# Optimization experiments

Hardware: AMD Instinct MI355X
Metric: run time of the kernel (lower is better)

## Reference

```python
"""Hybrid parallel-head-group backbone for a flow-matching generator over latent tokens.

Two trunk layers. Each layer: adaLN-modulated RMSNorm, then ONE combined input projection
whose columns are split among three parallel token mixers that read the same normalised input:
  A) grouped-query attention (8 q heads, 2 kv heads, head_dim 64) with per-head RMS-normalised
     q/k and 2-D axial rotary positions on latent tokens, bidirectional, swept in 128-query blocks;
     latent queries attend in one softmax to all latent keys plus all context keys;
  B) chunked spatial-gating MLP (gMLP SGU): u * (W_s norm(v) + b) with full 128x128 W_s per head group;
  C) multi-scale centred mean pooling (windows 2/4/8/16) minus identity, per-group linear, per-channel scale.
Mixer outputs are concatenated and passed through ONE output projection, gated residual add,
then an adaLN-modulated SwiGLU FFN with gated residual add. Context tokens go through the same
weights, modulated by c_ctx, and read only context tokens. Final RMSNorm on the latent stream.

Inputs: x (BATCH, SEQ, D_MODEL), c (BATCH, D_MODEL), ctx (BATCH, CTX_LEN, D_MODEL), c_ctx (D_MODEL,),
plus per-layer parameters stacked on a leading DEPTH axis.
Output: (BATCH, SEQ, D_MODEL) latent stream.
"""
import jax, jax.numpy as jnp
from jax import lax

D_MODEL = 1024
BATCH = 8
SEQ = 2048
DEPTH = 2

GRID_W = 64
CTX_LEN = 256
EPS = 1e-6

HEAD_DIM = 64
N_HEADS = D_MODEL // (2 * HEAD_DIM)
N_KV_HEADS = max(1, N_HEADS // 4)
Q_PER_KV = N_HEADS // N_KV_HEADS
ATTN_W = N_HEADS * HEAD_DIM
KV_W = N_KV_HEADS * HEAD_DIM
Q_BLOCK = 128
ROPE_THETA = 10000.0
ROPE_PAIRS_PER_AXIS = HEAD_DIM // 4
ATTN_SCALE = HEAD_DIM ** -0.5

CHUNK = 128
SGU_W = D_MODEL // 4
SGU_GROUPS = 4
SGU_GROUP_W = SGU_W // SGU_GROUPS

POOL_WINDOWS = (2, 4, 8, 16)
POOL_W = D_MODEL // 4
POOL_GROUPS = len(POOL_WINDOWS)
POOL_GROUP_W = POOL_W // POOL_GROUPS

MIX_W = ATTN_W + SGU_W + POOL_W
O_Q = 0
O_K = O_Q + ATTN_W
O_V = O_K + KV_W
O_G = O_V + KV_W
O_P = O_G + 2 * SGU_W
IN_W = O_P + POOL_W

D_FF = -(-8 * D_MODEL // (3 * 256)) * 256


def rms_norm(x, g):
    xf = x.astype(jnp.float32)
    y = xf * lax.rsqrt(jnp.mean(xf * xf, axis=-1, keepdims=True) + EPS)
    return (y * g.astype(jnp.float32)).astype(x.dtype)


def modulate(x, g, shift, scale):
    return rms_norm(x, g) * (1 + scale[:, None, :]) + shift[:, None, :]


def axial_rope(n_tokens):
    rows_count = n_tokens // GRID_W
    rows = jnp.repeat(jnp.arange(rows_count, dtype=jnp.float32), GRID_W)
    cols = jnp.tile(jnp.arange(GRID_W, dtype=jnp.float32), rows_count)
    inv = ROPE_THETA ** (-jnp.arange(ROPE_PAIRS_PER_AXIS, dtype=jnp.float32) / ROPE_PAIRS_PER_AXIS)
    ang = jnp.concatenate([rows[:, None] * inv, cols[:, None] * inv], axis=-1)
    return jnp.cos(ang), jnp.sin(ang)


def apply_rope(x, cos, sin):
    xf = x.astype(jnp.float32)
    x1, x2 = xf[..., : HEAD_DIM // 2], xf[..., HEAD_DIM // 2:]
    c = cos[None, :, None, :]
    s = sin[None, :, None, :]
    return jnp.concatenate([x1 * c - x2 * s, x2 * c + x1 * s], axis=-1).astype(x.dtype)


def q_heads(zq, q_norm):
    B, N = zq.shape[:2]
    return rms_norm(zq.reshape(B, N, N_HEADS, HEAD_DIM), q_norm)


def kv_heads(zk, zv, k_norm):
    B, N = zk.shape[:2]
    k = rms_norm(zk.reshape(B, N, N_KV_HEADS, HEAD_DIM), k_norm)
    v = zv.reshape(B, N, N_KV_HEADS, HEAD_DIM)
    return k, v


def latent_attention(q, k, v, k_ctx, v_ctx):
    B, S = q.shape[:2]
    L = k_ctx.shape[1]
    nb = S // Q_BLOCK
    qb = q.reshape(B, nb, Q_BLOCK, N_KV_HEADS, Q_PER_KV, HEAD_DIM).transpose(1, 0, 2, 3, 4, 5)

    def one_block(qblk):
        s_ctx = jnp.einsum('bqkgd,bskd->bkgqs', qblk, k_ctx).astype(jnp.float32)
        s_lat = jnp.einsum('bqkgd,bskd->bkgqs', qblk, k).astype(jnp.float32)
        s = jnp.concatenate([s_ctx, s_lat], axis=-1) * ATTN_SCALE
        p = jax.nn.softmax(s, axis=-1).astype(v.dtype)
        return (jnp.einsum('bkgqs,bskd->bqkgd', p[..., :L], v_ctx)
                + jnp.einsum('bkgqs,bskd->bqkgd', p[..., L:], v))

    o = lax.map(one_block, qb)
    return o.transpose(1, 0, 2, 3, 4, 5).reshape(B, S, ATTN_W)


def context_attention(q, k, v):
    B, L = q.shape[:2]
    qg = q.reshape(B, L, N_KV_HEADS, Q_PER_KV, HEAD_DIM)
    s = jnp.einsum('bqkgd,bskd->bkgqs', qg, k).astype(jnp.float32) * ATTN_SCALE
    p = jax.nn.softmax(s, axis=-1).astype(v.dtype)
    return jnp.einsum('bkgqs,bskd->bqkgd', p, v).reshape(B, L, ATTN_W)


def spatial_gating(zg, sgu_norm, w_s, b_s):
    B, N = zg.shape[:2]
    z = jax.nn.gelu(zg)
    u, v = z[..., :SGU_W], z[..., SGU_W:]
    v = rms_norm(v, sgu_norm).reshape(B, N // CHUNK, CHUNK, SGU_GROUPS, SGU_GROUP_W)
    mixed = jnp.einsum('hpq,bnqhc->bnphc', w_s, v) + b_s.T[:, :, None]
    return u * mixed.reshape(B, N, SGU_W)


def multiscale_pool(p, pool_w, pool_scale):
    B, N = p.shape[:2]
    pf = p.reshape(B, N, POOL_GROUPS, POOL_GROUP_W).astype(jnp.float32)
    cs = jnp.concatenate([jnp.zeros((B, 1, POOL_GROUPS, POOL_GROUP_W), jnp.float32),
                          jnp.cumsum(pf, axis=1)], axis=1)
    t = jnp.arange(N)
    means = []
    for g, w in enumerate(POOL_WINDOWS):
        lo = jnp.clip(t - w // 2, 0, N)
        hi = jnp.clip(t - w // 2 + w, 0, N)
        win_sum = cs[:, hi, g] - cs[:, lo, g]
        means.append(win_sum / (hi - lo).astype(jnp.float32)[None, :, None])
    d = (jnp.stack(means, axis=2) - pf).astype(p.dtype)
    out = jnp.einsum('bngc,gcd->bngd', d, pool_w).reshape(B, N, POOL_W)
    return out * pool_scale


def swiglu(h, w_gate, w_up, w_down):
    return (jax.nn.silu(h @ w_gate) * (h @ w_up)) @ w_down


def setup_inputs(seed: int = 0) -> dict:
    key = jax.random.key(seed)
    ks = jax.random.split(key, 24)
    f32 = jnp.float32

    def nrm(k, shape, s):
        return jax.random.normal(k, shape, f32) * s

    return {
        "x": nrm(ks[0], (BATCH, SEQ, D_MODEL), 1.0),
        "c": nrm(ks[1], (BATCH, D_MODEL), 1.0),
        "ctx": nrm(ks[2], (BATCH, CTX_LEN, D_MODEL), 1.0),
        "c_ctx": nrm(ks[3], (D_MODEL,), 1.0),
        "w_mod": nrm(ks[4], (DEPTH, D_MODEL, 6 * D_MODEL), 0.5 * D_MODEL ** -0.5),
        "b_mod": nrm(ks[5], (DEPTH, 6 * D_MODEL), 0.02),
        "norm1": 1.0 + nrm(ks[6], (DEPTH, D_MODEL), 0.02),
        "norm2": 1.0 + nrm(ks[7], (DEPTH, D_MODEL), 0.02),
        "w_in": nrm(ks[8], (DEPTH, D_MODEL, IN_W), D_MODEL ** -0.5),
        "q_norm": 1.0 + nrm(ks[9], (DEPTH, HEAD_DIM), 0.02),
        "k_norm": 1.0 + nrm(ks[10], (DEPTH, HEAD_DIM), 0.02),
        "sgu_norm": 1.0 + nrm(ks[11], (DEPTH, SGU_W), 0.02),
        "w_s": nrm(ks[12], (DEPTH, SGU_GROUPS, CHUNK, CHUNK), CHUNK ** -0.5),
        "b_s": 1.0 + nrm(ks[13], (DEPTH, SGU_GROUPS, CHUNK), 0.02),
        "pool_w": nrm(ks[14], (DEPTH, POOL_GROUPS, POOL_GROUP_W, POOL_GROUP_W), POOL_GROUP_W ** -0.5),
        "pool_scale": 1.0 + nrm(ks[15], (DEPTH, POOL_W), 0.02),
        "w_out": nrm(ks[16], (DEPTH, MIX_W, D_MODEL), MIX_W ** -0.5),
        "w_gate": nrm(ks[17], (DEPTH, D_MODEL, D_FF), D_MODEL ** -0.5),
        "w_up": nrm(ks[18], (DEPTH, D_MODEL, D_FF), D_MODEL ** -0.5),
        "w_down": nrm(ks[19], (DEPTH, D_FF, D_MODEL), D_FF ** -0.5),
        "final_norm": 1.0 + nrm(ks[20], (D_MODEL,), 0.02),
    }


def reference(x, c, ctx, c_ctx, w_mod, b_mod, norm1, norm2, w_in, q_norm, k_norm,
              sgu_norm, w_s, b_s, pool_w, pool_scale, w_out, w_gate, w_up, w_down,
              final_norm):
    cos, sin = axial_rope(x.shape[1])
    for l in range(DEPTH):
        last = l == DEPTH - 1
        mod = jax.nn.silu(c) @ w_mod[l] + b_mod[l]
        mod_c = jax.nn.silu(c_ctx)[None, :] @ w_mod[l] + b_mod[l]
        sh1, sc1, gt1, sh2, sc2, gt2 = jnp.split(mod, 6, axis=-1)
        csh1, csc1, cgt1, csh2, csc2, cgt2 = jnp.split(mod_c, 6, axis=-1)

        h = modulate(x, norm1[l], sh1, sc1)
        hc = modulate(ctx, norm1[l], csh1, csc1)
        z = h @ w_in[l]
        q = apply_rope(q_heads(z[..., O_Q:O_K], q_norm[l]), cos, sin)
        k, v = kv_heads(z[..., O_K:O_V], z[..., O_V:O_G], k_norm[l])
        k = apply_rope(k, cos, sin)

        if last:
            zc_kv = hc @ w_in[l][:, O_K:O_G]
            k_c, v_c = kv_heads(zc_kv[..., :KV_W], zc_kv[..., KV_W:], k_norm[l])
        else:
            zc = hc @ w_in[l]
            k_c, v_c = kv_heads(zc[..., O_K:O_V], zc[..., O_V:O_G], k_norm[l])

        attn = latent_attention(q, k, v, k_c, v_c)
        sgu = spatial_gating(z[..., O_G:O_P], sgu_norm[l], w_s[l], b_s[l])
        pool = multiscale_pool(z[..., O_P:], pool_w[l], pool_scale[l])
        mix = jnp.concatenate([attn, sgu, pool], axis=-1) @ w_out[l]

        if not last:
            q_c = q_heads(zc[..., O_Q:O_K], q_norm[l])
            attn_c = context_attention(q_c, k_c, v_c)
            sgu_c = spatial_gating(zc[..., O_G:O_P], sgu_norm[l], w_s[l], b_s[l])
            pool_c = multiscale_pool(zc[..., O_P:], pool_w[l], pool_scale[l])
            mix_c = jnp.concatenate([attn_c, sgu_c, pool_c], axis=-1) @ w_out[l]
            ctx = ctx + cgt1[:, None, :] * mix_c
            hc2 = modulate(ctx, norm2[l], csh2, csc2)
            ctx = ctx + cgt2[:, None, :] * swiglu(hc2, w_gate[l], w_up[l], w_down[l])

        x = x + gt1[:, None, :] * mix
        h2 = modulate(x, norm2[l], sh2, sc2)
        x = x + gt2[:, None, :] * swiglu(h2, w_gate[l], w_up[l], w_down[l])

    return rms_norm(x, final_norm)
```

## Files before the change

### kernel.hip

```cpp
#include <hip/hip_runtime.h>
#include <hip/hip_bf16.h>
#include <cstdio>
#include <cstdint>
#include <cmath>
namespace pg8 {
#define PG8_LAS __attribute__((address_space(3)))
typedef unsigned short bf16_t;
typedef short bf16x8 __attribute__((ext_vector_type(8)));
typedef float f32x4 __attribute__((ext_vector_type(4)));
typedef unsigned u32x4 __attribute__((ext_vector_type(4)));
constexpr int BM = 256, BK = 64, HALF = 128, HTB = HALF * BK * 2  , STAGE_BYTES = 8 * HTB, NXCD = 8, WGM = 8;

__host__ __device__ __forceinline__ int lds_byte(int r, int c) { const int st = (r >> 4) * 2 + (c >> 5), rr = r & 15, cc = c & 31, ob = rr * 64 + cc * 2; return st * 1024 + (ob ^ (((ob >> 9) & 1) << 5)); }
__host__ __device__ __forceinline__ void stage_rc(int b, int& R, int& C) { const int st = b / 1024, sb = b % 1024, swz = sb ^ (((sb >> 9) & 1) << 5); R = (st >> 1) * 16 + swz / 64; C = (st & 1) * 32 + (swz % 64) / 2; }
__host__ __device__ __forceinline__ int perm32(int rho) { const int n = rho >> 4, i = rho & 15; return 8 * (i >> 2) + 4 * n + (i & 3); }

struct Unit { int pm, pn, k0b, nt, slice; };
struct Gemm { const bf16_t* A; const bf16_t* Bt; int M, N, K; };

struct StaticOrder {
    static constexpr bool SPLIT = false;
    int nM, nN, nwg, G, c;
    __host__ __device__ void init(int M, int N, int G_, int c_) { nM = M / BM; nN = N / BM; nwg = nM * nN; G = G_; c = c_; }
    __host__ __device__ bool next(int i, Unit& u) const { const long L = (long)i * G + c; if (L >= nwg) return false; map((int)L, u); return true; }
// ... 509 lines not shown
  for(;t+1<NT;t+=2){
    STEP(pB0,pB1,pA0,pA1,t,(t+3<NT),(t+1<NT),(t+1<NT));       ENDW(t);   RESC(); ROT();
    STEP(pA0,pA1,pB0,pB1,t+1,(t+4<NT),(t+2<NT),(t+2<NT));     ENDW(t+1); RESC(); ROT();
  }
  STEP(pB0,pB1,pA0,pA1,NT-1,false,false,false); RESC();
  { float sacc=pB0[0]+pB0[1]; _Pragma("unroll") for(int r=2;r<16;++r)sacc+=pB0[r]; _Pragma("unroll") for(int r=0;r<16;++r)sacc+=pB1[r]; l_reg+=sacc;
    pw0=(u32x4){PKW(pB0,0),PKW(pB0,2),PKW(pB0,4),PKW(pB0,6)};pw1=(u32x4){PKW(pB0,8),PKW(pB0,10),PKW(pB0,12),PKW(pB0,14)};pw2=(u32x4){PKW(pB1,0),PKW(pB1,2),PKW(pB1,4),PKW(pB1,6)};pw3=(u32x4){PKW(pB1,8),PKW(pB1,10),PKW(pB1,12),PKW(pB1,14)};
    SBAR(); pv(o,vb0+sl_cur,PAF(0),PAF(1),PAF(2),PAF(3)); }
  #undef PKW
  #undef PAF
  #undef VFR
  #undef PIN
  #undef MX3
  #undef GAPA
  #undef GAPB
  #undef EX
  #undef VRD
  #undef KRD
  #undef STEP
  #undef ENDW
  {auto rr=__builtin_amdgcn_permlane32_swap(__float_as_uint(l_reg),__float_as_uint(l_reg),false,false);l_reg=__uint_as_float(rr[0])+__uint_as_float(rr[1]);}
  if(hi==0)wsf[32+r32]=l_reg;asm volatile("s_waitcnt lgkmcnt(0)":::"memory");
  float rli[16];
  #pragma unroll
  for(int r=0;r<16;++r)rli[r]=__builtin_amdgcn_rcpf(wsf[32+crow(r,hi)]);
  bf16*Ow=Ow0+(long)(wid*QBLK)*QP;
  { bf16*stg=(bf16*)(shm+LDS_OST)+wid*2048;
    #pragma unroll
    for(int r=0;r<16;++r){const int orow=crow(r,hi);
      #pragma unroll
      for(int d0=0;d0<2;++d0)stg[orow*64+d0*32+r32]=__float2bfloat16(o[d0][r]*rli[r]);}
    asm volatile("s_waitcnt lgkmcnt(0)":::"memory");
    #pragma unroll
    for(int i=0;i<4;++i){const int row=i*8+(lane>>3),ch=lane&7; const u32x4 v=*(const u32x4*)(stg+row*64+ch*8); ATTN_STORE16(Ow+(long)row*QP+ch*8,v);} }
  asm volatile("s_waitcnt lgkmcnt(0)\n\ts_barrier":::"memory");
  #undef DMA_K
  #undef DMA_V
  #undef CMASK
  #undef START
  #undef RESC
  #undef ROT
}
constexpr int ATTN_LDS_BYTES=LDS_BYTES;
#undef SBAR
#undef WAIT_BAR
}
constexpr int NWAVES = 8, NTHR = 512;
constexpr int DMODEL = 1024, NBATCH = 8, SEQ = 2048, CTXL = 256, DEPTH = 2;
constexpr int NLAT = NBATCH * SEQ, NCTX = NBATCH * CTXL, MT = NLAT + NCTX;
constexpr int INW = 1536, FF = 2816, NKEY = CTXL + SEQ, KVW = 128, MODW = 6144;
constexpr int O_K = 512, O_V = 640, O_G = 768, O_P = 1280;
constexpr float EPS = 1e-6f;
constexpr size_t MiB = 1u << 20;
constexpr size_t WS_CTL = 0, CTL_ZERO_BYTES = 1 * MiB + 128 * 1024;
constexpr size_t WS_MOD = 64 * 1024;
constexpr size_t WS_BIASIN = 1 * MiB;
constexpr size_t WS_ROPE = 1 * MiB + 128 * 1024;
constexpr size_t WS_WS = WS_ROPE + 512 * 1024;
constexpr size_t WS_PW = WS_WS + 256 * 1024;
constexpr size_t WS_WIN = 2 * MiB, WS_WOUT = 8 * MiB, WS_WGU = 12 * MiB, WS_WDN = 34 * MiB;
constexpr size_t WS_CTXRES = 45 * MiB;
constexpr size_t WS_H = 53 * MiB;
constexpr size_t WS_ACT = 89 * MiB;
constexpr size_t WS_Z = 89 * MiB, WS_MIX = 143 * MiB, WS_KB = 179 * MiB, WS_VB = WS_KB + 4608 * 1024;
constexpr size_t WS_BIAS = 188 * MiB;
constexpr size_t WS_END = 189 * MiB;
constexpr size_t WS_SLAB = 192 * MiB; constexpr int KSPLIT = 4;
constexpr size_t WS_XH = 224 * MiB;
static_assert(WS_SLAB + (size_t)32 * KSPLIT * 65536 * 4 <= WS_XH && WS_XH + (size_t)NLAT * DMODEL * 2 <= 256 * MiB, "slabs / fp16 stream inside 256 MiB");
constexpr size_t WS_RSSV = 872 * 1024;
constexpr size_t WS_RSS = 512 * 1024;
static_assert((4096 + 3456) * 4 <= 64 * 1024, "barrier words below the mod accumulators");
static_assert(WS_BIASIN + (size_t)DEPTH * 9 * INW * 4 <= CTL_ZERO_BYTES && WS_PW + (size_t)DEPTH * 4 * 64 * 64 * 2 <= WS_WIN && CTL_ZERO_BYTES <= WS_ROPE, "bias_in accumulators / small tables");
static_assert(WS_MOD + (size_t)DEPTH * 9 * MODW * 4 <= WS_RSS && WS_RSS + (size_t)5 * MT * 4 <= WS_RSSV && WS_RSSV + (size_t)DEPTH * MT * 4 <= CTL_ZERO_BYTES, "mod / rss inside memset region");
static_assert(WS_Z + (size_t)MT * INW * 2 <= WS_MIX && WS_MIX + (size_t)MT * 1024 * 2 <= WS_KB && WS_VB + (size_t)NBATCH * NKEY * KVW * 2 <= WS_END && WS_ACT + (size_t)MT * FF * 2 <= WS_END, "ws map");
static_assert(WS_WIN + (size_t)DEPTH * INW * 1024 * 2 <= WS_WOUT && WS_WOUT + (size_t)DEPTH * 1024 * 1024 * 2 <= WS_WGU && WS_WGU + (size_t)DEPTH * 2 * FF * 1024 * 2 <= WS_WDN && WS_WDN + (size_t)DEPTH * 1024 * FF * 2 <= WS_CTXRES, "ws map 2");
constexpr int LDSCTL_OFF = 131072, MISC_OFF = LDSCTL_OFF + 320;
constexpr int LDS_BYTES = 147456;

#define LAS __attribute__((address_space(3)))
typedef unsigned short bf16;
typedef unsigned v4u __attribute__((ext_vector_type(4)));
typedef unsigned v2u __attribute__((ext_vector_type(2)));
typedef float f32x4 __attribute__((ext_vector_type(4)));
typedef short bf16x8 __attribute__((ext_vector_type(8)));
#define LDS_WAIT() asm volatile("s_waitcnt lgkmcnt(0)" ::: "memory")
__device__ __forceinline__ unsigned f2bf(float f) { unsigned u = __builtin_bit_cast(unsigned, f); return (u + 0x7fffu + ((u >> 16) & 1u)) >> 16; }
__device__ __forceinline__ unsigned pk2(float lo, float hi) { return f2bf(lo) | (f2bf(hi) << 16); }
__device__ __forceinline__ float bflo(unsigned w) { return __builtin_bit_cast(float, w << 16); }
__device__ __forceinline__ float bfhi(unsigned w) { return __builtin_bit_cast(float, w & 0xffff0000u); }
__device__ __forceinline__ void unpack8(const v4u r, float (&f)[8]) { f[0] = bflo(r.x); f[1] = bfhi(r.x); f[2] = bflo(r.y); f[3] = bfhi(r.y); f[4] = bflo(r.z); f[5] = bfhi(r.z); f[6] = bflo(r.w); f[7] = bfhi(r.w); }
__device__ __forceinline__ v4u pack8(const float (&f)[8]) { v4u o; o.x = pk2(f[0], f[1]); o.y = pk2(f[2], f[3]); o.z = pk2(f[4], f[5]); o.w = pk2(f[6], f[7]); return o; }
__device__ __forceinline__ float wave_sum(float v) {
#pragma unroll
    for (int o = 1; o < 64; o <<= 1) v += __shfl_xor(v, o);
    return v;
}
__device__ __forceinline__ float gelu_tanh(float x) {
    const float y = 0.7978845608028654f * (x + 0.044715f * x * x * x);
    const float e = __builtin_amdgcn_exp2f(y * -2.8853900817779268f);
    return x * __builtin_amdgcn_rcpf(1.0f + e);
}

#define RLX_AGENT __ATOMIC_RELAXED, __HIP_MEMORY_SCOPE_AGENT
#define XB_TMO      128
#define XB_XCNT(j)  (256  + 64 * (j))
#define XB_XSUB(j)  (1280 + 64 * (j))
#define XB_XGEN(j)  (2304 + 64 * (j))
#define XB_TOP      3328
#define XB_TOPGEN   3392
#define XCD_BAR_WORDS 3456
#define XB_SPIN_CAP (1u << 18)

__device__ __forceinline__ unsigned xb_ld(unsigned* p)              { return __hip_atomic_load(p, __ATOMIC_RELAXED, __HIP_MEMORY_SCOPE_AGENT); }
__device__ __forceinline__ unsigned xb_add(unsigned* p, unsigned v) { return __hip_atomic_fetch_add(p, v, __ATOMIC_RELAXED, __HIP_MEMORY_SCOPE_AGENT); }
__device__ __forceinline__ unsigned xb_xcc_id() { return (unsigned)__builtin_amdgcn_s_getreg((3 << 11) | 20) & 0xFu; }
#define XB_SPIN(cond, bar) do { unsigned _sp = 0; while (cond) { __builtin_amdgcn_s_sleep(1); \
    if ((++_sp & 255u) == 0u) { if (xb_ld(&(bar)[XB_TMO])) break; if (_sp > XB_SPIN_CAP) { atomicAdd(&(bar)[XB_TMO], 1u); break; } } } } while (0)

struct XcdBarrier {
    unsigned* bar; unsigned x;
    volatile LAS unsigned* st;
};

__device__ __forceinline__ XcdBarrier xcd_barrier_post(unsigned* bar, volatile LAS unsigned* st) {
    XcdBarrier b; b.bar = bar; b.x = xb_xcc_id(); b.st = st;
// ... 6 lines not shown
    for (;;) {
        sum = 0u; cnt = 0u; mine = 0u;
#pragma unroll
        for (unsigned j = 0; j < 16; ++j) { const unsigned c = xb_ld(&bar[XB_XCNT(j)]); sum += c; cnt += (c > 0u) ? 1u : 0u; mine = (j == x) ? c : mine; }
        if (sum == G) break;
        __builtin_amdgcn_s_sleep(1);
        if ((++sp & 255u) == 0u) { if (xb_ld(&bar[XB_TMO])) break; if (sp > XB_SPIN_CAP) { atomicAdd(&bar[XB_TMO], 1u); break; } }
    }
    nloc = mine > 0u ? mine : 1u; nx = cnt > 0u ? cnt : 1u;
}

__device__ __forceinline__ void xcd_barrier(const XcdBarrier& b) {
    asm volatile("s_waitcnt vmcnt(0)" ::: "memory");
    __syncthreads();
    if (threadIdx.x == 0) {
        unsigned* bar = b.bar;
        __builtin_amdgcn_s_waitcnt(0);
        unsigned nloc = b.st[0], nx = b.st[1];
        if (nloc == 0u) { xcd_barrier_complete(bar, b.x, nloc, nx); b.st[0] = nloc; b.st[1] = nx; }
        const unsigned old = xb_add(&bar[XB_XSUB(b.x)], 1u);
        const unsigned gen = old / nloc;
        if (old + 1u == (gen + 1u) * nloc) {
            __builtin_amdgcn_fence(__ATOMIC_RELEASE, "agent");
            asm volatile("s_waitcnt vmcnt(0)" ::: "memory");
            const unsigned og = xb_add(&bar[XB_TOP], 1u);
            const unsigned tg = og / nx;
            if (og + 1u == (tg + 1u) * nx) xb_add(&bar[XB_TOPGEN], 1u);
            else XB_SPIN(xb_ld(&bar[XB_TOPGEN]) == tg, bar);
            __builtin_amdgcn_fence(__ATOMIC_ACQUIRE, "agent");
            xb_add(&bar[XB_XGEN(b.x)], 1u);
            asm volatile("s_waitcnt vmcnt(0)" ::: "memory");
        } else {
            XB_SPIN(xb_ld(&bar[XB_XGEN(b.x)]) == gen, bar);
            __builtin_amdgcn_fence(__ATOMIC_ACQUIRE, "agent");
            asm volatile("s_waitcnt vmcnt(0)" ::: "memory");
        }
    }
    __syncthreads();
}

constexpr int CW_PANEL = 8192;
constexpr int CW_BAR = 4096;
struct Args { const float* in[21]; float* out; unsigned char* ws; unsigned long long pad; };
struct Frame {
    LAS unsigned char* lds;
    int tid, lane, wave, vcu, G;
    float* out; unsigned char* ws;
};

__device__ __forceinline__ void relaunder(Frame& F) { int t = threadIdx.x; asm volatile("" : "+v"(t)); F.tid = t; F.lane = t & 63; F.wave = __builtin_amdgcn_readfirstlane(t >> 6); }
__device__ __forceinline__ void p0_transpose_item(const float* W, int K, int N, bf16* WT, int k0, int n0, int drow0, LAS float* scr, int lane) {
    float tv[32];
#pragma unroll
    for (int i = 0; i < 32; ++i) tv[i] = W[(size_t)(k0 + 2 * i + (lane >> 5)) * N + n0 + (lane & 31)];
#pragma unroll
    for (int i = 0; i < 32; ++i) scr[(2 * i + (lane >> 5)) * 33 + (lane & 31)] = tv[i];
    LDS_WAIT(); asm volatile("" ::: "memory");
    const int c = lane & 7;
#pragma unroll
    for (int j = 0; j < 4; ++j) { const int n = (lane >> 3) + 8 * j; const LAS float* s = scr + (8 * c) * 33 + n;
        v4u o; o.x = pk2(s[0 * 33], s[1 * 33]); o.y = pk2(s[2 * 33], s[3 * 33]); o.z = pk2(s[4 * 33], s[5 * 33]); o.w = pk2(s[6 * 33], s[7 * 33]);
        *(v4u*)(WT + (size_t)(drow0 + n) * K + k0 + 8 * c) = o; }
    LDS_WAIT(); asm volatile("" ::: "memory");
}
__device__ __forceinline__ void norm_phase(Frame& F, const float* lat, const float* ctx, int nrows, const float* g, const float* modl, int sc_off, bf16* H, float* rss);
__device__ __forceinline__ void transpose_set(const Args& A, Frame& F, int set, int widx, int nw) {
    LAS float* scr = (LAS float*)(F.lds + F.wave * 16384);
    constexpr int I_IN = 16 * 48, I_OUT = 16 * 32, I_G = 16 * 88, I_D = 44 * 32;
    const int total = set == 0 ? 2 * I_IN + I_OUT : set == 1 ? 2 * I_G + I_D + I_OUT : 2 * I_G + I_D;
    for (int it = widx; it < total; it += nw) {
        int r = it, kind, l;
        if (set == 0) { if (r < 2 * I_IN) { kind = 0; l = r / I_IN; r %= I_IN; } else { kind = 1; l = 0; r -= 2 * I_IN; } }
        else { l = set - 1; if (r < 2 * I_G) kind = 2; else if (r < 2 * I_G + I_D) { kind = 3; r -= 2 * I_G; } else { kind = 1; l = 1; r -= 2 * I_G + I_D; } }
        if (kind == 0) { const int kb = r / 48, nb = r % 48; p0_transpose_item(A.in[8] + (size_t)l * 1024 * INW, 1024, INW, (bf16*)(F.ws + WS_WIN) + (size_t)l * INW * 1024, 64 * kb, 32 * nb, 32 * nb, scr, F.lane); }
        else if (kind == 1) { const int kb = r / 32, nb = r % 32; p0_transpose_item(A.in[16] + (size_t)l * 1024 * 1024, 1024, 1024, (bf16*)(F.ws + WS_WOUT) + (size_t)l * 1024 * 1024, 64 * kb, 32 * nb, 32 * nb, scr, F.lane); }
        else if (kind == 2) { const int up = r >= I_G; if (up) r -= I_G; const int kb = r / 88, nb = r % 88, n0 = 32 * nb;
            p0_transpose_item(A.in[up ? 18 : 17] + (size_t)l * 1024 * FF, 1024, FF, (bf16*)(F.ws + WS_WGU) + (size_t)l * 2 * FF * 1024, 64 * kb, n0, 256 * (n0 >> 7) + (n0 & 127) + (up ? 128 : 0), scr, F.lane); }
        else { const int kb = r / 32, nb = r % 32; p0_transpose_item(A.in[19] + (size_t)l * FF * 1024, FF, 1024, (bf16*)(F.ws + WS_WDN) + (size_t)l * 1024 * FF, 64 * kb, 32 * nb, 32 * nb, scr, F.lane); }
    }
}
__device__ __forceinline__ void tail_transposes(const Args& A, Frame& F, int set, int nwg) {
    relaunder(F);
    const int G = F.G, rounds = (nwg + G - 1) / G; int first_idle = nwg - G * (rounds - 1); if (first_idle >= G) first_idle = 0;
    if ((int)blockIdx.x >= first_idle) transpose_set(A, F, set, ((int)blockIdx.x - first_idle) * NWAVES + F.wave, (G - first_idle) * NWAVES);
}
__device__ __forceinline__ void p0_prologue(const Args& A, Frame& F) {
    relaunder(F);
    const int gw = F.vcu * NWAVES + F.wave, NGW = F.G * NWAVES;
    const int gt = F.vcu * NTHR + F.tid, NGT = F.G * NTHR;
    LAS float* S = (LAS float*)F.lds;
    {   f32x4 cv[5];
#pragma unroll
        for (int i = 0; i < 5; ++i) { const int q = min(F.tid + NTHR * i, 2303); cv[i] = q < 2048 ? *(const f32x4*)(A.in[1] + 4 * q) : *(const f32x4*)(A.in[3] + 4 * (q - 2048)); }
#pragma unroll
        for (int i = 0; i < 5; ++i) { const int q = F.tid + NTHR * i; if (q < 2304) { f32x4 o;
#pragma unroll
            for (int e = 0; e < 4; ++e) o[e] = cv[i][e] * __builtin_amdgcn_rcpf(1.0f + __builtin_amdgcn_exp2f(cv[i][e] * -1.4426950408889634f));
            *(LAS f32x4*)(S + 4 * q) = o; } }
    }
    __syncthreads();
    float* mod = (float*)(F.ws + WS_MOD);
    constexpr int MOD_KS = 16, MOD_KL = 1024 / MOD_KS, MOD_ITEMS = DEPTH * (MODW / 64) * MOD_KS;
    unsigned* mod_cnt = (unsigned*)(F.ws + WS_CTL) + 64 * 10;
    for (int it = gw; it < MOD_ITEMS; it += NGW) {
        const int ks = it % MOD_KS, cgp = (it / MOD_KS) % (MODW / 64), l = it / (MOD_KS * (MODW / 64));
        const int n = cgp * 64 + F.lane, k0 = ks * MOD_KL;
        const float* wp = A.in[4] + (size_t)l * 1024 * MODW + (size_t)k0 * MODW + n;
        float a[9];
#pragma unroll
        for (int r = 0; r < 9; ++r) a[r] = 0.f;
#pragma unroll 16
        for (int kk = 0; kk < MOD_KL; ++kk) { const float w = wp[(size_t)kk * MODW];
#pragma unroll
            for (int r = 0; r < 9; ++r) a[r] += S[r * 1024 + k0 + kk] * w; }
        if (ks == 0) { const float bv = A.in[5][l * MODW + n];
#pragma unroll
            for (int r = 0; r < 9; ++r) a[r] += bv; }
#pragma unroll
        for (int r = 0; r < 9; ++r) atomicAdd(mod + ((size_t)l * 9 + r) * MODW + n, a[r]);
    }
    asm volatile("s_waitcnt vmcnt(0)" ::: "memory");
    __syncthreads();
    if (F.tid == 0) { __builtin_amdgcn_fence(__ATOMIC_RELEASE, "agent"); asm volatile("s_waitcnt vmcnt(0)" ::: "memory");
        __hip_atomic_fetch_add(mod_cnt, 1u, __ATOMIC_RELAXED, __HIP_MEMORY_SCOPE_AGENT); }
    float* rc = (float*)(F.ws + WS_ROPE); float* rs = rc + SEQ * 32;
    for (int i = gt; i < SEQ * 32; i += NGT) { const int tok = i >> 5, p = i & 31; const float pos = (float)(p < 16 ? (tok >> 6) : (tok & 63));
        const float inv = exp2f(-(float)(p & 15) * (13.287712379549449f / 16.0f));
        const float ang = pos * inv; const float nrev = rintf(ang * 0.15915494309189535f);
        float r = fmaf(-nrev, 6.2831855f, ang); r = fmaf(-nrev, -1.7484555e-7f, r);
        rc[i] = __cosf(r); rs[i] = __sinf(r); }
    bf16* wsb = (bf16*)(F.ws + WS_WS);
    for (int i = gt; i < DEPTH * 4 * 128 * 128; i += NGT) wsb[i] = (bf16)f2bf(A.in[12][i]);
    bf16* pwb = (bf16*)(F.ws + WS_PW);
    for (int i = gt; i < DEPTH * 4 * 64 * 64; i += NGT) { const int c = i & 63, d = (i >> 6) & 63, lg = i >> 12; pwb[i] = (bf16)f2bf(A.in[14][(size_t)lg * 4096 + c * 64 + d]); }
    transpose_set(A, F, 0, gw, NGW);
    if (F.tid == 0) { unsigned sp = 0;
        while (__hip_atomic_load(mod_cnt, __ATOMIC_RELAXED, __HIP_MEMORY_SCOPE_AGENT) < (unsigned)F.G) { __builtin_amdgcn_s_sleep(2); if (++sp > (1u << 20)) break; }
        __builtin_amdgcn_fence(__ATOMIC_ACQUIRE, "agent"); asm volatile("s_waitcnt vmcnt(0)" ::: "memory"); }
    __syncthreads();
    norm_phase(F, A.in[0], A.in[2], MT, A.in[6], mod, 1024, (bf16*)(F.ws + WS_H), (float*)(F.ws + WS_RSS) + 3 * MT);
    relaunder(F);
    __syncthreads();
    {   LAS float* SH = (LAS float*)F.lds;
        f32x4 tv[9];
#pragma unroll
        for (int i = 0; i < 9; ++i) { const int q = F.tid + NTHR * i, row = q >> 8, c4 = q & 255; tv[i] = *(const f32x4*)(mod + (size_t)(row / 9) * 9 * MODW + (size_t)(row % 9) * MODW + 4 * c4); }
#pragma unroll
        for (int i = 0; i < 9; ++i) { const int q = F.tid + NTHR * i; *(LAS f32x4*)(SH + 4 * q) = tv[i]; }
        __syncthreads();
        float* bacc = (float*)(F.ws + WS_BIASIN);
        const int gw2 = F.vcu * NWAVES + F.wave;
        for (int it = gw2; it < DEPTH * (INW / 64) * 16; it += NGW) {
            const int ks = it & 15, cgp = (it >> 4) % (INW / 64), l = it / (16 * (INW / 64));
            const int n = cgp * 64 + F.lane, k0 = ks * 64;
            const float* wp = A.in[8] + (size_t)l * 1024 * INW + (size_t)k0 * INW + n;
            float a[9];
#pragma unroll
            for (int r = 0; r < 9; ++r) a[r] = 0.f;
#pragma unroll
            for (int h2 = 0; h2 < 64; h2 += 32) { float wv[32];
#pragma unroll
                for (int kk = 0; kk < 32; ++kk) wv[kk] = wp[(size_t)(h2 + kk) * INW];
#pragma unroll
                for (int kq = 0; kq < 32; ++kq) {
#pragma unroll
                    for (int r = 0; r < 9; ++r) a[r] += SH[(l * 9 + r) * 1024 + k0 + h2 + kq] * wv[kq]; } }
#pragma unroll
            for (int r = 0; r < 9; ++r) atomicAdd(bacc + ((size_t)l * 9 + r) * INW + n, a[r]);
        }
    }
}

__device__ __forceinline__ void norm_phase(Frame& F, const float* lat, const float* ctx, int nrows, const float* g, const float* modl, int sc_off, bf16* H, float* rss) {
    relaunder(F);
    const int gw = F.vcu * NWAVES + F.wave, NGW = F.G * NWAVES;
    for (int row = gw; row < nrows; row += NGW) {
        const bool isl = row < NLAT; const int b = isl ? (row >> 11) : 8;
        const f32x4* xr = (const f32x4*)(isl ? lat + (size_t)row * DMODEL : ctx + (size_t)(row - NLAT) * DMODEL) + F.lane;
        f32x4 v[4]; float s = 0.f;
#pragma unroll
        for (int j = 0; j < 4; ++j) { v[j] = xr[64 * j]; s += (v[j].x * v[j].x + v[j].y * v[j].y) + (v[j].z * v[j].z + v[j].w * v[j].w); }
        s = wave_sum(s);
        if (F.lane == 0) rss[row] = s;
        const f32x4* g4 = (const f32x4*)g + F.lane; const f32x4* sc4 = (const f32x4*)(modl + (size_t)b * MODW + sc_off) + F.lane;
        v2u* o8 = (v2u*)(H + (size_t)row * DMODEL) + F.lane;
#pragma unroll
        for (int j = 0; j < 4; ++j) { const f32x4 y = v[j] * g4[64 * j] * (sc4[64 * j] + 1.0f); v2u o; o.x = pk2(y.x, y.y); o.y = pk2(y.z, y.w); o8[64 * j] = o; }
    }
}
__device__ __forceinline__ void ctx_combine_phase(Frame& F, const float* slabs, const float* base_ctx, float* out_ctx, const float* gate, const float* gn, const float* scn, bf16* H, float* rss) {
    relaunder(F);
    const int gw = F.vcu * NWAVES + F.wave, NGW = F.G * NWAVES, lane = F.lane;
    for (int R = gw; R < NCTX; R += NGW) {
        const int pmc = R >> 8, r = R & 255;
        f32x4 sv[4][KSPLIT], bv[4];
#pragma unroll
        for (int j = 0; j < 4; ++j) { bv[j] = *(const f32x4*)(base_ctx + (size_t)R * DMODEL + 256 * j + 4 * lane);
#pragma unroll
            for (int q = 0; q < KSPLIT; ++q) sv[j][q] = *(const f32x4*)(slabs + (size_t)((j * 8 + pmc) * KSPLIT + q) * 65536 + (size_t)r * 256 + 4 * lane); }
        float ss = 0.f; f32x4 x[4];
#pragma unroll
        for (int j = 0; j < 4; ++j) { f32x4 a = sv[j][0];
#pragma unroll
            for (int q = 1; q < KSPLIT; ++q) a += sv[j][q];
            x[j] = bv[j] + *(const f32x4*)(gate + 8 * MODW + 256 * j + 4 * lane) * a;
            ss += (x[j].x * x[j].x + x[j].y * x[j].y) + (x[j].z * x[j].z + x[j].w * x[j].w); }
        ss = wave_sum(ss);
        if (lane == 0) rss[NLAT + R] = ss;
#pragma unroll
        for (int j = 0; j < 4; ++j) { const int c = 256 * j + 4 * lane; *(f32x4*)(out_ctx + (size_t)R * DMODEL + c) = x[j];
            const f32x4 y = x[j] * *(const f32x4*)(gn + c) * (*(const f32x4*)(scn + 8 * MODW + c) + 1.0f); v2u o; o.x = pk2(y.x, y.y); o.y = pk2(y.z, y.w); *(v2u*)(H + (size_t)(NLAT + R) * DMODEL + c) = o; }
    }
}
__device__ __forceinline__ void bias_phase(Frame& F, const float* mod, int sel) {
    relaunder(F);
    LAS bf16* S = (LAS bf16*)F.lds;
    constexpr int SP = 1032;
    {
        f32x4 tv[18];
#pragma unroll
        for (int i = 0; i < 18; ++i) { const int q = F.tid + NTHR * i, row = q >> 8, c4 = q & 255, tb = row / 9, r = row % 9;
            tv[i] = *(const f32x4*)(mod + (size_t)(tb >> 1) * 9 * MODW + (size_t)r * MODW + ((tb & 1) ? 3072 : 0) + 4 * c4); }
#pragma unroll
// ... 203 lines not shown
    volatile LAS unsigned* tk = (volatile LAS unsigned*)(F.lds + MISC_OFF) + 16;
    for (;;) {
        relaunder(F);
        if (F.tid == 0) tk[0] = atomicAdd(ctr, 1u);
        __syncthreads();
        const unsigned it = tk[0];
        __syncthreads();
        if (it >= (unsigned)(NCH * 8)) break;
        const int ord = (int)(it / NCH), ci = (int)(it % NCH);
        const int k = ord == 0 ? 7 : ord == 1 ? 6 : ord < 6 ? ord - 2 : ord == 6 ? 5 : 4;
        if (k < 4) sgu_item(A, F, l, ci, k, Z, MIX, (const float*)(F.ws + WS_RSSV) + (size_t)l * MT);
        else if (k == 4) pool_item<0>(A, F, l, ci, Z, MIX); else if (k == 5) pool_item<1>(A, F, l, ci, Z, MIX); else if (k == 6) pool_item<2>(A, F, l, ci, Z, MIX); else pool_item<3>(A, F, l, ci, Z, MIX);
    }
    bias_phase(F, (const float*)(F.ws + WS_MOD), l);
}

__device__ __forceinline__ void attention_phase(Frame& F, int l, char* lds, bf16* MIX, const bf16* KB, const bf16* VB) {
    const int nunits = (l == 0) ? 576 : 512;
    for (int i = 0;; ++i) {
        const int u = F.vcu + i * F.G; if (u >= nunits) break;
        const attn_body::bf16 *q, *k, *v; int NT;
        if (u < 512) { const int b = (u & 255) >> 5, r = (u & 31) + 32 * (u >> 8), h = r >> 3, qb = r & 7;
            q = (const attn_body::bf16*)MIX + ((size_t)b * SEQ + qb * 256) * 1024 + h * 64; k = (const attn_body::bf16*)KB + (size_t)b * NKEY * KVW + (h >> 2) * 64; v = (const attn_body::bf16*)VB + (size_t)b * NKEY * KVW + (h >> 2) * 64; NT = NKEY / 64; }
        else { const int c = u - 512, b = c >> 3, h = c & 7;
            q = (const attn_body::bf16*)MIX + ((size_t)NLAT + b * CTXL) * 1024 + h * 64; k = (const attn_body::bf16*)KB + (size_t)b * NKEY * KVW + (h >> 2) * 64; v = (const attn_body::bf16*)VB + (size_t)b * NKEY * KVW + (h >> 2) * 64; NT = CTXL / 64; }
        attn_body::attn_unit<8>(q, k, v, (attn_body::bf16*)q, NT, lds);
    }
}

__global__ void __launch_bounds__(NTHR, 2) fwd_megakernel(const Args args) {
    const Args& A = args;
    extern __shared__ __attribute__((aligned(16))) unsigned char lds[];
    Frame F;
    F.lds = (LAS unsigned char*)lds;
    relaunder(F);
    for (int u = threadIdx.x; u < (LDS_BYTES - LDSCTL_OFF) / 4; u += NTHR) ((LAS unsigned*)((LAS unsigned char*)lds + LDSCTL_OFF))[u] = 0u;
    __syncthreads();
    (void)xcd_barrier_post((unsigned*)(args.ws + WS_CTL) + CW_BAR, (volatile LAS unsigned*)((LAS unsigned char*)lds + MISC_OFF) + 8);
#define GRID_BAR() do { __attribute__((address_space(1))) unsigned* bp_ = (__attribute__((address_space(1))) unsigned*)((unsigned*)(args.ws + WS_CTL) + CW_BAR); asm volatile("" : "+s"(bp_)); XcdBarrier b_; b_.bar = (unsigned*)bp_; b_.x = xb_xcc_id(); b_.st = (volatile LAS unsigned*)((LAS unsigned char*)lds + MISC_OFF) + 8; xcd_barrier(b_); } while (0)
    F.G = gridDim.x; { const int bx = blockIdx.x; F.vcu = (F.G % 8 == 0) ? (bx % 8) * (F.G / 8) + bx / 8 : bx; }
    F.out = args.out; F.ws = args.ws;
#define GASP __attribute__((address_space(1)))
#define WSL() ({ GASP unsigned char* w_ = (GASP unsigned char*)args.ws; asm volatile("" : "+s"(w_)); (unsigned char*)w_; })
#define P_H ((bf16*)(WSL() + WS_H))
#define P_Z ((bf16*)(WSL() + WS_Z))
#define P_MIX ((bf16*)(WSL() + WS_MIX))
#define P_KB ((bf16*)(WSL() + WS_KB))
#define P_VB ((bf16*)(WSL() + WS_VB))
#define P_ACT ((bf16*)(WSL() + WS_ACT))
#define P_CTXRES ((float*)(WSL() + WS_CTXRES))
#define P_XRES ({ GASP float* o_ = (GASP float*)args.out; asm volatile("" : "+s"(o_)); (float*)o_; })
#define P_MOD ((const float*)(WSL() + WS_MOD))
#define P_RSS ((float*)(WSL() + WS_RSS))
#define P_BIASIN ((const float*)(WSL() + WS_BIASIN))
#define P_BIASGU ((const float*)(WSL() + WS_BIAS) + (size_t)DEPTH * 9 * INW)
#define P_SLABS ((float*)(WSL() + WS_SLAB))
#define P_XH ((unsigned short*)(WSL() + WS_XH))

    p0_prologue(args, F);
    GRID_BAR();
    {
        const int Mrows = (0 == 0) ? MT : NLAT;
        {   pg8::Gemm g{P_H, (const bf16*)(WSL() + WS_WIN) + (size_t)0 * INW * 1024, MT, INW, 1024}; pg8::StaticOrder S; S.init(MT, INW, F.G, (int)blockIdx.x);
            pg8::EpiStoreBf16 E{P_Z, INW, P_RSS + (0 == 0 ? 3 : 1) * MT, P_BIASIN + (size_t)0 * 9 * INW, INW, F.lds, (float*)(WSL() + WS_RSSV) + (size_t)0 * MT};
            pg8::gemm_phase<pg8::EpiStoreBf16, pg8::StaticOrder, true, true>(F.lds, g, S, E); }
        tail_transposes(args, F, 1, (MT / 256) * (INW / 256));
        GRID_BAR();
        prep_phase(args, F, 0, P_Z, P_MIX, P_KB, P_VB);
        GRID_BAR();
        attention_phase(F, 0, (char*)lds, P_MIX, P_KB, P_VB);
        GRID_BAR();
        {   pg8::Gemm g{P_MIX, (const bf16*)(WSL() + WS_WOUT) + (size_t)0 * 1024 * 1024, Mrows, 1024, 1024};
            pg8::EpiResid<true> E{A.in[0], P_XH, (P_MOD + (size_t)0 * 9 * MODW) + 2048, A.in[7] + 0 * DMODEL, (P_MOD + (size_t)0 * 9 * MODW) + 4096, P_H, P_RSS + (0 == 0 ? 0 : 2) * MT};
            if (0 == 0) { pg8::SliceOrder S2; S2.init(1024, KSPLIT, F.G, (int)blockIdx.x); pg8::EpiSlab E2{P_SLABS}; pg8::gemm_phase<pg8::EpiSlab, pg8::SliceOrder, true, true>(F.lds, g, S2, E2); }
            pg8::StaticOrder S; S.init(NLAT, 1024, F.G, (int)blockIdx.x); pg8::gemm_phase<pg8::EpiResid<true>, pg8::StaticOrder, false, true>(F.lds, g, S, E); }
        GRID_BAR();
        if (0 == 0) { ctx_combine_phase(F, P_SLABS, ((0 == 0) ? A.in[2] : (const float*)P_CTXRES), P_CTXRES, (P_MOD + (size_t)0 * 9 * MODW) + 2048, A.in[7] + 0 * DMODEL, (P_MOD + (size_t)0 * 9 * MODW) + 4096, P_H, P_RSS + 0 * MT); GRID_BAR(); }
        {   pg8::Gemm g{P_H, (const bf16*)(WSL() + WS_WGU) + (size_t)0 * 2 * FF * 1024, Mrows, 2 * FF, 1024}; pg8::CtxFirstOrder S; S.init(2 * FF, F.G, (int)blockIdx.x);
            unsigned* ctx_done = (unsigned*)(WSL() + WS_CTL) + 64 * 11;
            pg8::EpiSwiGLU E{P_ACT, FF, P_RSS + (0 == 0 ? 0 : 2) * MT, P_BIASGU + (size_t)0 * 9 * 2 * FF, 2 * FF, F.lds, ctx_done};
            pg8::gemm_phase<pg8::EpiSwiGLU, pg8::CtxFirstOrder, true, true>(F.lds, g, S, E);
            {   const int nwg = (MT / 256) * (2 * FF / 256), G = F.G, rounds = (nwg + G - 1) / G; int first_idle = nwg - G * (rounds - 1); if (first_idle >= G) first_idle = 0;
                if ((int)blockIdx.x >= first_idle) {
                    if (threadIdx.x == 0) { unsigned sp = 0;
                        while (__hip_atomic_load(ctx_done, __ATOMIC_RELAXED, __HIP_MEMORY_SCOPE_AGENT) < 8u * (2 * FF / 256)) { __builtin_amdgcn_s_sleep(2); if (++sp > (1u << 20)) break; }
                        __builtin_amdgcn_fence(__ATOMIC_ACQUIRE, "agent"); asm volatile("s_waitcnt vmcnt(0)" ::: "memory"); }
                    __syncthreads();
                    pg8::Gemm g2{P_ACT, (const bf16*)(WSL() + WS_WDN) + (size_t)0 * 1024 * FF, Mrows, 1024, FF};
                    pg8::SliceOrder S2; S2.init(FF, KSPLIT, G - first_idle, (int)blockIdx.x - first_idle); pg8::EpiSlab E2{P_SLABS};
                    pg8::gemm_phase<pg8::EpiSlab, pg8::SliceOrder, true, true>(F.lds, g2, S2, E2); } } }
        GRID_BAR();
        ctx_combine_phase(F, P_SLABS, P_CTXRES, P_CTXRES, (P_MOD + (size_t)0 * 9 * MODW) + 5120, A.in[6] + 1 * DMODEL, P_MOD + (size_t)1 * 9 * MODW + 1024, P_H, P_RSS + 1 * MT);
        {   pg8::Gemm g{P_ACT, (const bf16*)(WSL() + WS_WDN) + (size_t)0 * 1024 * FF, Mrows, 1024, FF}; pg8::StaticOrder S; S.init(NLAT, 1024, F.G, (int)blockIdx.x);
            const int nl = (0 + 1 < DEPTH) ? 0 + 1 : 0;
            pg8::EpiResid<false> E{P_XH, P_XH, (P_MOD + (size_t)0 * 9 * MODW) + 5120, A.in[6] + nl * DMODEL, P_MOD + (size_t)nl * 9 * MODW + 1024, P_H, P_RSS + 1 * MT};
            pg8::gemm_phase<pg8::EpiResid<false>, pg8::StaticOrder, false, true>(F.lds, g, S, E); }
        GRID_BAR();
    }
    {
        const int Mrows = (1 == 0) ? MT : NLAT;
        {   pg8::Gemm g{P_H, (const bf16*)(WSL() + WS_WIN) + (size_t)1 * INW * 1024, MT, INW, 1024}; pg8::StaticOrder S; S.init(MT, INW, F.G, (int)blockIdx.x);
            pg8::EpiStoreBf16 E{P_Z, INW, P_RSS + (1 == 0 ? 3 : 1) * MT, P_BIASIN + (size_t)1 * 9 * INW, INW, F.lds, (float*)(WSL() + WS_RSSV) + (size_t)1 * MT};
            pg8::gemm_phase<pg8::EpiStoreBf16, pg8::StaticOrder, true, true>(F.lds, g, S, E); }
        tail_transposes(args, F, 2, (MT / 256) * (INW / 256));
        GRID_BAR();
        prep_phase(args, F, 1, P_Z, P_MIX, P_KB, P_VB);
        GRID_BAR();
        attention_phase(F, 1, (char*)lds, P_MIX, P_KB, P_VB);
        GRID_BAR();
        {   pg8::Gemm g{P_MIX, (const bf16*)(WSL() + WS_WOUT) + (size_t)1 * 1024 * 1024, Mrows, 1024, 1024};
            pg8::EpiResid<false> E{P_XH, P_XH, (P_MOD + (size_t)1 * 9 * MODW) + 2048, A.in[7] + 1 * DMODEL, (P_MOD + (size_t)1 * 9 * MODW) + 4096, P_H, P_RSS + (1 == 0 ? 0 : 2) * MT};
            pg8::StaticOrder S; S.init(NLAT, 1024, F.G, (int)blockIdx.x); pg8::gemm_phase<pg8::EpiResid<false>, pg8::StaticOrder, false, true>(F.lds, g, S, E);
// ... 43 lines not shown
```

Measured before the change: 1.161 ms.

## Replace in-prologue counter spin with grid barrier before norm and bias phases

Removes the ad-hoc atomic counter spin-wait inside the prologue that let the first norm and bias-in accumulation start before all modulation atomics finished. Instead it inserts a full grid barrier after the prologue, then runs norm_phase and the shared bias_phase, writing bias-in accumulators to the common WS_BIAS region. It also marks one-shot weight reads in the prologue as nontemporal to reduce cache pollution. This trades early overlap for an extra grid-wide barrier but simplifies synchronisation and reuses the generic bias path.

```diff
diff --git a/kernel.hip b/kernel.hip
--- a/kernel.hip
+++ b/kernel.hip
@@ -585,10 +585,9 @@
 constexpr int O_K = 512, O_V = 640, O_G = 768, O_P = 1280;
 constexpr float EPS = 1e-6f;
 constexpr size_t MiB = 1u << 20;
-constexpr size_t WS_CTL = 0, CTL_ZERO_BYTES = 1 * MiB + 128 * 1024;
+constexpr size_t WS_CTL = 0, CTL_ZERO_BYTES = 1 * MiB;
 constexpr size_t WS_MOD = 64 * 1024;
-constexpr size_t WS_BIASIN = 1 * MiB;
-constexpr size_t WS_ROPE = 1 * MiB + 128 * 1024;
+constexpr size_t WS_ROPE = 1 * MiB;
 constexpr size_t WS_WS = WS_ROPE + 512 * 1024;
 constexpr size_t WS_PW = WS_WS + 256 * 1024;
 constexpr size_t WS_WIN = 2 * MiB, WS_WOUT = 8 * MiB, WS_WGU = 12 * MiB, WS_WDN = 34 * MiB;
@@ -604,7 +603,6 @@
 constexpr size_t WS_RSSV = 872 * 1024;
 constexpr size_t WS_RSS = 512 * 1024;
 static_assert((4096 + 3456) * 4 <= 64 * 1024, "barrier words below the mod accumulators");
-static_assert(WS_BIASIN + (size_t)DEPTH * 9 * INW * 4 <= CTL_ZERO_BYTES && WS_PW + (size_t)DEPTH * 4 * 64 * 64 * 2 <= WS_WIN && CTL_ZERO_BYTES <= WS_ROPE, "bias_in accumulators / small tables");
 static_assert(WS_MOD + (size_t)DEPTH * 9 * MODW * 4 <= WS_RSS && WS_RSS + (size_t)5 * MT * 4 <= WS_RSSV && WS_RSSV + (size_t)DEPTH * MT * 4 <= CTL_ZERO_BYTES, "mod / rss inside memset region");
 static_assert(WS_Z + (size_t)MT * INW * 2 <= WS_MIX && WS_MIX + (size_t)MT * 1024 * 2 <= WS_KB && WS_VB + (size_t)NBATCH * NKEY * KVW * 2 <= WS_END && WS_ACT + (size_t)MT * FF * 2 <= WS_END, "ws map");
 static_assert(WS_WIN + (size_t)DEPTH * INW * 1024 * 2 <= WS_WOUT && WS_WOUT + (size_t)DEPTH * 1024 * 1024 * 2 <= WS_WGU && WS_WGU + (size_t)DEPTH * 2 * FF * 1024 * 2 <= WS_WDN && WS_WDN + (size_t)DEPTH * 1024 * FF * 2 <= WS_CTXRES, "ws map 2");
@@ -717,7 +715,7 @@
 __device__ __forceinline__ void p0_transpose_item(const float* W, int K, int N, bf16* WT, int k0, int n0, int drow0, LAS float* scr, int lane) {
     float tv[32];
 #pragma unroll
-    for (int i = 0; i < 32; ++i) tv[i] = W[(size_t)(k0 + 2 * i + (lane >> 5)) * N + n0 + (lane & 31)];
+    for (int i = 0; i < 32; ++i) tv[i] = __builtin_nontemporal_load(&W[(size_t)(k0 + 2 * i + (lane >> 5)) * N + n0 + (lane & 31)]);
 #pragma unroll
     for (int i = 0; i < 32; ++i) scr[(2 * i + (lane >> 5)) * 33 + (lane & 31)] = tv[i];
     LDS_WAIT(); asm volatile("" ::: "memory");
@@ -728,7 +726,6 @@
         *(v4u*)(WT + (size_t)(drow0 + n) * K + k0 + 8 * c) = o; }
     LDS_WAIT(); asm volatile("" ::: "memory");
 }
-__device__ __forceinline__ void norm_phase(Frame& F, const float* lat, const float* ctx, int nrows, const float* g, const float* modl, int sc_off, bf16* H, float* rss);
 __device__ __forceinline__ void transpose_set(const Args& A, Frame& F, int set, int widx, int nw) {
     LAS float* scr = (LAS float*)(F.lds + F.wave * 16384);
     constexpr int I_IN = 16 * 48, I_OUT = 16 * 32, I_G = 16 * 88, I_D = 44 * 32;
@@ -766,7 +763,6 @@
     __syncthreads();
     float* mod = (float*)(F.ws + WS_MOD);
     constexpr int MOD_KS = 16, MOD_KL = 1024 / MOD_KS, MOD_ITEMS = DEPTH * (MODW / 64) * MOD_KS;
-    unsigned* mod_cnt = (unsigned*)(F.ws + WS_CTL) + 64 * 10;
     for (int it = gw; it < MOD_ITEMS; it += NGW) {
         const int ks = it % MOD_KS, cgp = (it / MOD_KS) % (MODW / 64), l = it / (MOD_KS * (MODW / 64));
         const int n = cgp * 64 + F.lane, k0 = ks * MOD_KL;
@@ -775,7 +771,7 @@
 #pragma unroll
         for (int r = 0; r < 9; ++r) a[r] = 0.f;
 #pragma unroll 16
-        for (int kk = 0; kk < MOD_KL; ++kk) { const float w = wp[(size_t)kk * MODW];
+        for (int kk = 0; kk < MOD_KL; ++kk) { const float w = __builtin_nontemporal_load(&wp[(size_t)kk * MODW]);
 #pragma unroll
             for (int r = 0; r < 9; ++r) a[r] += S[r * 1024 + k0 + kk] * w; }
         if (ks == 0) { const float bv = A.in[5][l * MODW + n];
@@ -784,10 +780,7 @@
 #pragma unroll
         for (int r = 0; r < 9; ++r) atomicAdd(mod + ((size_t)l * 9 + r) * MODW + n, a[r]);
     }
-    asm volatile("s_waitcnt vmcnt(0)" ::: "memory");
     __syncthreads();
-    if (F.tid == 0) { __builtin_amdgcn_fence(__ATOMIC_RELEASE, "agent"); asm volatile("s_waitcnt vmcnt(0)" ::: "memory");
-        __hip_atomic_fetch_add(mod_cnt, 1u, __ATOMIC_RELAXED, __HIP_MEMORY_SCOPE_AGENT); }
     float* rc = (float*)(F.ws + WS_ROPE); float* rs = rc + SEQ * 32;
     for (int i = gt; i < SEQ * 32; i += NGT) { const int tok = i >> 5, p = i & 31; const float pos = (float)(p < 16 ? (tok >> 6) : (tok & 63));
         const float inv = exp2f(-(float)(p & 15) * (13.287712379549449f / 16.0f));
@@ -799,41 +792,6 @@
     bf16* pwb = (bf16*)(F.ws + WS_PW);
     for (int i = gt; i < DEPTH * 4 * 64 * 64; i += NGT) { const int c = i & 63, d = (i >> 6) & 63, lg = i >> 12; pwb[i] = (bf16)f2bf(A.in[14][(size_t)lg * 4096 + c * 64 + d]); }
     transpose_set(A, F, 0, gw, NGW);
-    if (F.tid == 0) { unsigned sp = 0;
-        while (__hip_atomic_load(mod_cnt, __ATOMIC_RELAXED, __HIP_MEMORY_SCOPE_AGENT) < (unsigned)F.G) { __builtin_amdgcn_s_sleep(2); if (++sp > (1u << 20)) break; }
-        __builtin_amdgcn_fence(__ATOMIC_ACQUIRE, "agent"); asm volatile("s_waitcnt vmcnt(0)" ::: "memory"); }
-    __syncthreads();
-    norm_phase(F, A.in[0], A.in[2], MT, A.in[6], mod, 1024, (bf16*)(F.ws + WS_H), (float*)(F.ws + WS_RSS) + 3 * MT);
-    relaunder(F);
-    __syncthreads();
-    {   LAS float* SH = (LAS float*)F.lds;
-        f32x4 tv[9];
-#pragma unroll
-        for (int i = 0; i < 9; ++i) { const int q = F.tid + NTHR * i, row = q >> 8, c4 = q & 255; tv[i] = *(const f32x4*)(mod + (size_t)(row / 9) * 9 * MODW + (size_t)(row % 9) * MODW + 4 * c4); }
-#pragma unroll
-        for (int i = 0; i < 9; ++i) { const int q = F.tid + NTHR * i; *(LAS f32x4*)(SH + 4 * q) = tv[i]; }
-        __syncthreads();
-        float* bacc = (float*)(F.ws + WS_BIASIN);
-        const int gw2 = F.vcu * NWAVES + F.wave;
-        for (int it = gw2; it < DEPTH * (INW / 64) * 16; it += NGW) {
-            const int ks = it & 15, cgp = (it >> 4) % (INW / 64), l = it / (16 * (INW / 64));
-            const int n = cgp * 64 + F.lane, k0 = ks * 64;
-            const float* wp = A.in[8] + (size_t)l * 1024 * INW + (size_t)k0 * INW + n;
-            float a[9];
-#pragma unroll
-            for (int r = 0; r < 9; ++r) a[r] = 0.f;
-#pragma unroll
-            for (int h2 = 0; h2 < 64; h2 += 32) { float wv[32];
-#pragma unroll
-                for (int kk = 0; kk < 32; ++kk) wv[kk] = wp[(size_t)(h2 + kk) * INW];
-#pragma unroll
-                for (int kq = 0; kq < 32; ++kq) {
-#pragma unroll
-                    for (int r = 0; r < 9; ++r) a[r] += SH[(l * 9 + r) * 1024 + k0 + h2 + kq] * wv[kq]; } }
-#pragma unroll
-            for (int r = 0; r < 9; ++r) atomicAdd(bacc + ((size_t)l * 9 + r) * INW + n, a[r]);
-        }
-    }
 }
 
 __device__ __forceinline__ void norm_phase(Frame& F, const float* lat, const float* ctx, int nrows, const float* g, const float* modl, int sc_off, bf16* H, float* rss) {
@@ -1143,12 +1101,15 @@
 #define P_XRES ({ GASP float* o_ = (GASP float*)args.out; asm volatile("" : "+s"(o_)); (float*)o_; })
 #define P_MOD ((const float*)(WSL() + WS_MOD))
 #define P_RSS ((float*)(WSL() + WS_RSS))
-#define P_BIASIN ((const float*)(WSL() + WS_BIASIN))
+#define P_BIASIN ((const float*)(WSL() + WS_BIAS))
 #define P_BIASGU ((const float*)(WSL() + WS_BIAS) + (size_t)DEPTH * 9 * INW)
 #define P_SLABS ((float*)(WSL() + WS_SLAB))
 #define P_XH ((unsigned short*)(WSL() + WS_XH))
 
     p0_prologue(args, F);
+    GRID_BAR();
+    norm_phase(F, A.in[0], A.in[2], MT, A.in[6], P_MOD, 1024, P_H, P_RSS + 3 * MT);
+    bias_phase(F, P_MOD, -1);
     GRID_BAR();
     {
         const int Mrows = (0 == 0) ? MT : NLAT;
```

After: 1.144 ms. Within noise of the previous version (-1.5%).
